# Performance work log

Hardware: AMD Instinct MI355X
Metric: run time of the kernel (lower is better)

Reference implementation:

```python
import jax, jax.numpy as jnp
from jax import lax

D_MODEL = 2048
BATCH = 4
SEQ = 2048
DEPTH = 2

N_MIXERS = 2
ATTN_HEAD_DIM = 64
ATTN_Q_HEADS = D_MODEL // ATTN_HEAD_DIM
ATTN_KV_HEADS = 8
ATTN_GROUP = ATTN_Q_HEADS // ATTN_KV_HEADS
WINDOW = 128
ATTN_BLOCK = 128
ROPE_THETA = 10000.0
ATTN_QKV_W = (ATTN_Q_HEADS + 2 * ATTN_KV_HEADS) * ATTN_HEAD_DIM
MLSTM_HEADS = 4
MLSTM_DV = D_MODEL // MLSTM_HEADS
MLSTM_DK = MLSTM_DV // 2
MLSTM_CHUNK = 64
MLSTM_QK_W = MLSTM_HEADS * MLSTM_DK
MLSTM_V_W = MLSTM_HEADS * MLSTM_DV
MLSTM_IN_W = 2 * MLSTM_QK_W + 2 * MLSTM_V_W + 4 * MLSTM_HEADS
D_FF = 4 * D_MODEL
DEEPNORM_ALPHA = (2.0 * DEPTH) ** 0.25
DEEPNORM_BETA = (8.0 * DEPTH) ** -0.25
LN_EPS = 1e-5
HEAD_NORM_EPS = 1e-6


def layer_norm(x, g, b):
    xf = x.astype(jnp.float32)
    mu = jnp.mean(xf, axis=-1, keepdims=True)
    var = jnp.mean(jnp.square(xf - mu), axis=-1, keepdims=True)
    y = (xf - mu) * lax.rsqrt(var + LN_EPS)
    return (y * g.astype(jnp.float32) + b.astype(jnp.float32)).astype(x.dtype)


def rope_cos_sin(positions):
    inv_freq = 1.0 / (ROPE_THETA ** (jnp.arange(0, ATTN_HEAD_DIM, 2, dtype=jnp.float32) / ATTN_HEAD_DIM))
    ang = positions.astype(jnp.float32)[..., None] * inv_freq
    ang = jnp.concatenate([ang, ang], axis=-1)
    return jnp.cos(ang), jnp.sin(ang)


def apply_rope(t, cos, sin):
    t1, t2 = jnp.split(t, 2, axis=-1)
    rot = jnp.concatenate([-t2, t1], axis=-1)
    return (t * cos + rot * sin).astype(t.dtype)


def windowed_gqa_sink(h, positions, w_qkv, b_qkv, sink, w_o, b_o):
    B, S, _ = h.shape
    nb = S // ATTN_BLOCK
    proj = h @ w_qkv + b_qkv
    q, k, v = jnp.split(proj, [ATTN_Q_HEADS * ATTN_HEAD_DIM,
                               (ATTN_Q_HEADS + ATTN_KV_HEADS) * ATTN_HEAD_DIM], axis=-1)
    q = q.reshape(B, S, ATTN_KV_HEADS, ATTN_GROUP, ATTN_HEAD_DIM)
    k = k.reshape(B, S, ATTN_KV_HEADS, ATTN_HEAD_DIM)
    v = v.reshape(B, S, ATTN_KV_HEADS, ATTN_HEAD_DIM)
    cos, sin = rope_cos_sin(positions)
    q = apply_rope(q, cos[:, :, None, None, :], sin[:, :, None, None, :])
    k = apply_rope(k, cos[:, :, None, :], sin[:, :, None, :])
    qb = q.reshape(B, nb, ATTN_BLOCK, ATTN_KV_HEADS, ATTN_GROUP, ATTN_HEAD_DIM)
    pad = ((0, 0), (ATTN_BLOCK, ATTN_BLOCK), (0, 0), (0, 0))
    kp = jnp.pad(k, pad).reshape(B, nb + 2, ATTN_BLOCK, ATTN_KV_HEADS, ATTN_HEAD_DIM)
    vp = jnp.pad(v, pad).reshape(B, nb + 2, ATTN_BLOCK, ATTN_KV_HEADS, ATTN_HEAD_DIM)
    kw = jnp.concatenate([kp[:, :-2], kp[:, 1:-1], kp[:, 2:]], axis=2)
    vw = jnp.concatenate([vp[:, :-2], vp[:, 1:-1], vp[:, 2:]], axis=2)
    s = jnp.einsum('bnqhgd,bnkhd->bnhgqk', qb, kw).astype(jnp.float32) * (ATTN_HEAD_DIM ** -0.5)
    blk = jnp.arange(nb)[:, None, None] * ATTN_BLOCK
    qpos = blk + jnp.arange(ATTN_BLOCK)[None, :, None]
    kpos = blk - ATTN_BLOCK + jnp.arange(3 * ATTN_BLOCK)[None, None, :]
    valid = (jnp.abs(kpos - qpos) <= WINDOW) & (kpos >= 0) & (kpos < S)
    s = jnp.where(valid[None, :, None, None], s, -jnp.inf)
    sk = sink.astype(jnp.float32).reshape(1, 1, ATTN_KV_HEADS, ATTN_GROUP, 1, 1)
    m = jnp.maximum(jnp.max(s, axis=-1, keepdims=True), sk)
    p = jnp.exp(s - m)
    p = p / (jnp.sum(p, axis=-1, keepdims=True) + jnp.exp(sk - m))
    o = jnp.einsum('bnhgqk,bnkhd->bnqhgd', p.astype(vw.dtype), vw)
    o = o.reshape(B, S, ATTN_Q_HEADS * ATTN_HEAD_DIM)
    return o @ w_o + b_o


def mlstm_chunkwise(q, k, v, log_i, log_f):
    Z, S, H, _ = q.shape
    L = MLSTM_CHUNK
    nc = S // L
    def to_chunks(t):
        t = t.reshape((Z, nc, L) + t.shape[2:])
        return jnp.moveaxis(jnp.swapaxes(t, 2, 3), 1, 0)
    qc, kc, vc = to_chunks(q), to_chunks(k), to_chunks(v)
    lic, lfc = to_chunks(log_i), to_chunks(log_f)
    tril = jnp.tril(jnp.ones((L, L), dtype=bool))

    def body(carry, inp):
        C, n, m = carry
        qq, kk, vv, li, lf = inp
        g = jnp.cumsum(lf, axis=-1)
        G = g[..., -1]
        a = g + m[..., None]
        Dm = g[..., :, None] - g[..., None, :] + li[..., None, :]
        Dm = jnp.where(tril, Dm, -jnp.inf)
        m_t = jnp.maximum(a, jnp.max(Dm, axis=-1))
        ea = jnp.exp(a - m_t)
        sc = jnp.einsum('zhtd,zhsd->zhts', qq, kk) * jnp.exp(Dm - m_t[..., None])
        num = ea[..., None] * jnp.einsum('zhtd,zhdv->zhtv', qq, C) + jnp.einsum('zhts,zhsv->zhtv', sc, vv)
        den = ea * jnp.einsum('zhtd,zhd->zht', qq, n) + jnp.sum(sc, axis=-1)
        hh = num / jnp.maximum(jnp.abs(den), jnp.exp(-m_t))[..., None]
        w_log = G[..., None] - g + li
        m_new = jnp.maximum(G + m, jnp.max(w_log, axis=-1))
        decay = jnp.exp(G + m - m_new)
        w = jnp.exp(w_log - m_new[..., None])
        C_new = decay[..., None, None] * C + jnp.einsum('zhs,zhsd,zhsv->zhdv', w, kk, vv)
        n_new = decay[..., None] * n + jnp.einsum('zhs,zhsd->zhd', w, kk)
        return (C_new, n_new, m_new), hh

    init = (jnp.zeros((Z, H, MLSTM_DK, MLSTM_DV), jnp.float32),
            jnp.zeros((Z, H, MLSTM_DK), jnp.float32),
            jnp.full((Z, H), -1e30, jnp.float32))
    _, hs = lax.scan(body, init, (qc, kc, vc, lic, lfc))
    hs = jnp.swapaxes(jnp.moveaxis(hs, 0, 1), 2, 3)
    return hs.reshape(Z, S, H, MLSTM_DV)


def bidir_mlstm(h, w_in, b_in, norm_w, w_o, b_o):
    B, S, _ = h.shape
    proj = h @ w_in + b_in
    q, k, v, o, gates = jnp.split(proj, [MLSTM_QK_W, 2 * MLSTM_QK_W, 2 * MLSTM_QK_W + MLSTM_V_W,
                                         2 * MLSTM_QK_W + 2 * MLSTM_V_W], axis=-1)
    f32 = jnp.float32
    q = q.astype(f32).reshape(B, S, MLSTM_HEADS, MLSTM_DK) * (MLSTM_DK ** -0.5)
    k = k.astype(f32).reshape(B, S, MLSTM_HEADS, MLSTM_DK)
    v = v.astype(f32).reshape(B, S, MLSTM_HEADS, MLSTM_DV)
    gates = gates.astype(f32).reshape(B, S, 4, MLSTM_HEADS)
    both = lambda fw, bw: jnp.concatenate([fw, jnp.flip(bw, axis=1)], axis=0)
    log_i = both(gates[:, :, 0], gates[:, :, 2])
    log_f = jax.nn.log_sigmoid(both(gates[:, :, 1], gates[:, :, 3]))
    hz = mlstm_chunkwise(both(q, q), both(k, k), both(v, v), log_i, log_f)
    hsum = hz[:B] + jnp.flip(hz[B:], axis=1)
    mu = jnp.mean(hsum, axis=-1, keepdims=True)
    var = jnp.mean(jnp.square(hsum - mu), axis=-1, keepdims=True)
    hn = (hsum - mu) * lax.rsqrt(var + HEAD_NORM_EPS)
    hn = hn * norm_w.astype(f32).reshape(MLSTM_HEADS, MLSTM_DV)
    y = jax.nn.sigmoid(o.astype(f32)) * hn.reshape(B, S, MLSTM_V_W)
    return y.astype(h.dtype) @ w_o + b_o


def sq_relu_mlp(h, w1, b1, w2, b2):
    u = jnp.square(jax.nn.relu(h @ w1 + b1))
    return u @ w2 + b2


def setup_inputs(seed: int = 0) -> dict:
    key = jax.random.key(seed)
    ks = jax.random.split(key, 24)
    n_attn = (DEPTH + 1) // N_MIXERS
    n_ml = DEPTH // N_MIXERS
    f32 = jnp.float32
    def w(k, shape, fan_in, gain=1.0):
        return jax.random.normal(k, shape, f32) * (gain * fan_in ** -0.5)
    def small(k, shape, s=0.02):
        return jax.random.normal(k, shape, f32) * s
    x = jax.random.normal(ks[0], (BATCH, SEQ, D_MODEL), f32)
    c = jax.random.normal(ks[1], (BATCH, D_MODEL), f32)
    positions = jnp.broadcast_to(jnp.arange(SEQ, dtype=jnp.int32)[None, :], (BATCH, SEQ))
    attn_w_qkv = w(ks[2], (n_attn, D_MODEL, ATTN_QKV_W), D_MODEL)
    attn_b_qkv = small(ks[3], (n_attn, ATTN_QKV_W))
    attn_sink = jax.random.normal(ks[4], (n_attn, ATTN_Q_HEADS), f32)
    attn_w_o = w(ks[5], (n_attn, ATTN_Q_HEADS * ATTN_HEAD_DIM, D_MODEL), ATTN_Q_HEADS * ATTN_HEAD_DIM, DEEPNORM_BETA)
    attn_b_o = small(ks[6], (n_attn, D_MODEL))
    mlstm_w_in = w(ks[7], (n_ml, D_MODEL, MLSTM_IN_W), D_MODEL)
    f_bias = jnp.linspace(3.0, 6.0, MLSTM_HEADS, dtype=f32)
    gate_bias = jnp.zeros((4, MLSTM_HEADS), f32).at[1].set(f_bias).at[3].set(f_bias)
    base_bias = jnp.concatenate([jnp.zeros((MLSTM_IN_W - 4 * MLSTM_HEADS,), f32), gate_bias.reshape(-1)])
    mlstm_b_in = small(ks[8], (n_ml, MLSTM_IN_W), 0.1) + base_bias
    mlstm_norm_w = 1.0 + small(ks[9], (n_ml, MLSTM_V_W))
    mlstm_w_o = w(ks[10], (n_ml, MLSTM_V_W, D_MODEL), MLSTM_V_W, DEEPNORM_BETA)
    mlstm_b_o = small(ks[11], (n_ml, D_MODEL))
    mod_w = w(ks[12], (DEPTH, D_MODEL, 6 * D_MODEL), D_MODEL, 0.5)
    mod_b = small(ks[13], (DEPTH, 6 * D_MODEL))
    mlp_w1 = w(ks[14], (DEPTH, D_MODEL, D_FF), D_MODEL)
    mlp_b1 = small(ks[15], (DEPTH, D_FF))
    mlp_w2 = w(ks[16], (DEPTH, D_FF, D_MODEL), D_FF, DEEPNORM_BETA)
    mlp_b2 = small(ks[17], (DEPTH, D_MODEL))
    ln_mix_g = 1.0 + small(ks[18], (DEPTH, D_MODEL))
    ln_mix_b = small(ks[19], (DEPTH, D_MODEL))
    ln_mlp_g = 1.0 + small(ks[20], (DEPTH, D_MODEL))
    ln_mlp_b = small(ks[21], (DEPTH, D_MODEL))
    return {'x': x, 'c': c, 'positions': positions,
            'attn_w_qkv': attn_w_qkv, 'attn_b_qkv': attn_b_qkv, 'attn_sink': attn_sink,
            'attn_w_o': attn_w_o, 'attn_b_o': attn_b_o,
            'mlstm_w_in': mlstm_w_in, 'mlstm_b_in': mlstm_b_in, 'mlstm_norm_w': mlstm_norm_w,
            'mlstm_w_o': mlstm_w_o, 'mlstm_b_o': mlstm_b_o,
            'mod_w': mod_w, 'mod_b': mod_b,
            'mlp_w1': mlp_w1, 'mlp_b1': mlp_b1, 'mlp_w2': mlp_w2, 'mlp_b2': mlp_b2,
            'ln_mix_g': ln_mix_g, 'ln_mix_b': ln_mix_b, 'ln_mlp_g': ln_mlp_g, 'ln_mlp_b': ln_mlp_b}


def reference(x, c, positions, attn_w_qkv, attn_b_qkv, attn_sink, attn_w_o, attn_b_o,
              mlstm_w_in, mlstm_b_in, mlstm_norm_w, mlstm_w_o, mlstm_b_o,
              mod_w, mod_b, mlp_w1, mlp_b1, mlp_w2, mlp_b2,
              ln_mix_g, ln_mix_b, ln_mlp_g, ln_mlp_b):
    c_act = jax.nn.silu(c)
    for i in range(DEPTH):
        mod = c_act @ mod_w[i] + mod_b[i]
        sh_m, sc_m, g_m, sh_f, sc_f, g_f = jnp.split(mod, 6, axis=-1)
        hmix = x * (1.0 + sc_m[:, None, :]) + sh_m[:, None, :]
        j = i // N_MIXERS
        if i % N_MIXERS == 0:
            y = windowed_gqa_sink(hmix, positions, attn_w_qkv[j], attn_b_qkv[j], attn_sink[j],
                                  attn_w_o[j], attn_b_o[j])
        else:
            y = bidir_mlstm(hmix, mlstm_w_in[j], mlstm_b_in[j], mlstm_norm_w[j],
# ... rest of the reference not shown
```

## Files before the change

### kernel.hip

```cpp
#include <hip/hip_runtime.h>
#include <hip/hip_cooperative_groups.h>
#include <cstdio>
#include <cstdint>
#include <cmath>

constexpr int D = 2048, BATCH = 4, SEQ = 2048, M = BATCH * SEQ;
constexpr int QKV_W = 3072, NQH = 32, NKVH = 8;
constexpr int ML_H = 4, ML_DV = 512, ML_DK = 256, ML_IN = 6160, ML_INP = 6144;
constexpr int DFF = 8192;
constexpr float ALPHA = 1.4142135623730951f;
constexpr float LN_EPS = 1e-5f, HN_EPS = 1e-6f;
constexpr float LOG2E = 1.4426950408889634f;
constexpr float QSCALE = 0.125f * LOG2E;
constexpr int NWAVES = 8, NTHREADS = 512;

namespace pg8 {
#define PG8_LAS __attribute__((address_space(3)))
typedef unsigned short bf16_t;
typedef short bf16x8 __attribute__((ext_vector_type(8)));
typedef float f32x4 __attribute__((ext_vector_type(4)));
typedef unsigned u32x4 __attribute__((ext_vector_type(4)));
constexpr int BM = 256, BK = 64, HALF = 128, HTB = HALF * BK * 2  , STAGE_BYTES = 8 * HTB, NXCD = 8, WGM = 8;

__host__ __device__ __forceinline__ int lds_byte(int r, int c) { const int st = (r >> 4) * 2 + (c >> 5), rr = r & 15, cc = c & 31, ob = rr * 64 + cc * 2; return st * 1024 + (ob ^ (((ob >> 9) & 1) << 5)); }
// ... 353 lines not shown
#pragma unroll
        for (int j = 0; j < 8; ++j) { const int col = 4 * (64 * j + lane);
            v[j] = v[j] * rstd * *(const f32x4*)(g + col) + *(const f32x4*)(bta + col);
            *(f32x4*)(xo + (size_t)row * D + col) = v[j];
            if (HAS_H) { const float* mr = modl + (size_t)b * 6 * D;
                v[j] = v[j] * (*(const f32x4*)(mr + sc_off + col) + 1.0f) + *(const f32x4*)(mr + sh_off + col);
                v2u o; o.x = pk2(v[j][0], v[j][1]); o.y = pk2(v[j][2], v[j][3]);
                *(v2u*)(h + (size_t)row * D + col) = o; } }
        if (GATES) {
            float* gates = (float*)(a.ws + WS_GATES); const float* b_in = a.in[I_MBIN];
            float mine = 0.f;
#pragma unroll 1
            for (int gi = 0; gi < 16; ++gi) { float acc = 0.f;
#pragma unroll
                for (int j = 0; j < 8; ++j) { const f32x4 w = *(const LAS f32x4*)(wgt + gi * D + 4 * (64 * j + lane)); acc += (v[j][0] * w[0] + v[j][1] * w[1]) + (v[j][2] * w[2] + v[j][3] * w[3]); }
                acc = wave_sum(acc); if (lane == gi) mine = acc; }
            if (lane < 16) gates[(size_t)row * 16 + lane] = mine + b_in[ML_INP + lane];
        }
    }
    if (GATES) __syncthreads();
}

__device__ __forceinline__ void phase_headnorm(const Args& a) {
    const int tid = threadIdx.x, lane = tid & 63, wave = __builtin_amdgcn_readfirstlane(tid >> 6), G = gridDim.x;
    const bf16* hz = (const bf16*)(a.ws + WS_HZ); const bf16* proj = (const bf16*)(a.ws + WS_BIG); bf16* ym = (bf16*)(a.ws + WS_AO); const float* nw = a.in[I_MNW];
    const int gw = blockIdx.x * NWAVES + wave, NGW = G * NWAVES;
    for (int it = gw; it < M * ML_H; it += NGW) {
        const int row = it >> 2, hh = it & 3; const size_t off = (size_t)row * D + hh * ML_DV + lane * 8;
        const v4u f = *(const v4u*)(hz + off), bw = *(const v4u*)(hz + MD + off), ov = *(const v4u*)(proj + (size_t)row * ML_INP + 4096 + hh * ML_DV + lane * 8);
        float v[8]; float s = 0.f;
#pragma unroll
        for (int e = 0; e < 4; ++e) { v[2 * e] = bflo(f[e]) + bflo(bw[e]); v[2 * e + 1] = bfhi(f[e]) + bfhi(bw[e]); s += v[2 * e] + v[2 * e + 1]; }
        const float mean = wave_sum(s) * (1.f / ML_DV); float s2 = 0.f;
#pragma unroll
        for (int e = 0; e < 8; ++e) { v[e] -= mean; s2 += v[e] * v[e]; }
        const float rstd = 1.0f / sqrtf(wave_sum(s2) * (1.f / ML_DV) + HN_EPS);
        const f32x4 w0 = *(const f32x4*)(nw + hh * ML_DV + lane * 8), w1 = *(const f32x4*)(nw + hh * ML_DV + lane * 8 + 4);
        float y[8];
#pragma unroll
        for (int e = 0; e < 8; ++e) { const float og = (e & 1) ? bfhi(ov[e >> 1]) : bflo(ov[e >> 1]); const float wv = e < 4 ? w0[e] : w1[e - 4];
            y[e] = (1.f / (1.f + __expf(-og))) * (v[e] * rstd * wv); }
        v4u o; o.x = pk2(y[0], y[1]); o.y = pk2(y[2], y[3]); o.z = pk2(y[4], y[5]); o.w = pk2(y[6], y[7]);
        *(v4u*)(ym + off) = o;
    }
}

typedef short bf16x8_t __attribute__((ext_vector_type(8)));
typedef short s16x4_t __attribute__((ext_vector_type(4)));
typedef float f32x16 __attribute__((ext_vector_type(16)));
constexpr int AT_KCS = 6160, AT_VDS = 24640, AT_K = 0, AT_V = 8 * AT_KCS, AT_WS = AT_V + 2 * AT_VDS;
static_assert(AT_WS + NWAVES * 64 * 4 <= LDS_BYTES, "attention LDS");
__device__ __forceinline__ int crow(int r, int hi) { return (r & 3) + 8 * (r >> 2) + 4 * hi; }
__device__ __forceinline__ s16x4_t lds_tr16(const LAS unsigned char* p) { return __builtin_bit_cast(s16x4_t, __builtin_amdgcn_ds_read_tr16_b64_v4i16((LAS s16x4_t*)p)); }
__device__ __forceinline__ unsigned cvtpk(float lo, float hi) { unsigned r; asm volatile("v_cvt_pk_bf16_f32 %0, %1, %2" : "=v"(r) : "v"(lo), "v"(hi)); return r; }

__device__ __forceinline__ void phase_attn(const Args& a, LAS unsigned char* lds) {
    const int tid = threadIdx.x, lane = tid & 63, r32 = lane & 31, hi = lane >> 5, wid = __builtin_amdgcn_readfirstlane(tid >> 6), G = gridDim.x;
    const bf16* qkv = (const bf16*)(a.ws + WS_BIG); bf16* O = (bf16*)(a.ws + WS_AO); const float* sink = a.in[I_ASINK];
    LAS float* wsf = (LAS float*)(lds + AT_WS) + wid * 64;
    const LAS unsigned char* kfrag0 = lds + AT_K + hi * AT_KCS + r32 * 16;
    const LAS unsigned char* vfrag0 = lds + AT_V + ((lane >> 4) & 1) * 32 + (lane & 3) * 8 + (4 * hi + ((lane & 15) >> 2)) * 64;
    for (int u = blockIdx.x; u < BATCH * NKVH * (SEQ / 128); u += G) {
        const int kvh = u & 7, nb = (u >> 3) & 15, b = u >> 7, blk = nb * 128;
        __syncthreads();
#pragma unroll
        for (int i = 0; i < 6; ++i) {
            const int p = i * NTHREADS + tid, key = p >> 3, c = p & 7, kpos = blk - 128 + key;
            v4u kv = (v4u){0u, 0u, 0u, 0u}, vv = (v4u){0u, 0u, 0u, 0u};
            if ((unsigned)kpos < (unsigned)SEQ) { const bf16* src = qkv + ((size_t)b * SEQ + kpos) * QKV_W + 2048 + kvh * 64 + c * 8; kv = *(const v4u*)src; vv = *(const v4u*)(src + 512); }
            *(LAS v4u*)(lds + AT_K + c * AT_KCS + key * 16) = kv;
            *(LAS v4u*)(lds + AT_V + (c >> 2) * AT_VDS + key * 64 + (c & 3) * 16) = vv;
        }
        __syncthreads();
        const int hq = kvh * 4 + (wid >> 1);
        const float sink2 = sink[hq] * LOG2E;
        for (int sbi = 0; sbi < 2; ++sbi) {
            const int sb = 2 * (wid & 1) + sbi, qo = 32 * sb, tlo = sb >> 1;
            const bf16* qrow = qkv + ((size_t)b * SEQ + blk + qo + r32) * QKV_W + hq * 64 + hi * 8;
            bf16x8_t qr[4];
#pragma unroll
            for (int d0 = 0; d0 < 4; ++d0) qr[d0] = *(const bf16x8_t*)(qrow + d0 * 16);
            float m = sink2, l = hi ? 0.f : 1.f;
            f32x16 o0 = {}, o1 = {};
            for (int kt = tlo; kt < tlo + 5; ++kt) {
                f32x16 p0 = {}, p1 = {};
                const LAS unsigned char* kb = kfrag0 + kt * 1024;
#pragma unroll
                for (int d0 = 0; d0 < 4; ++d0) {
                    const bf16x8_t k0 = *(const LAS bf16x8_t*)(kb + d0 * 2 * AT_KCS), k1 = *(const LAS bf16x8_t*)(kb + d0 * 2 * AT_KCS + 512);
                    p0 = __builtin_amdgcn_mfma_f32_32x32x16_bf16(k0, qr[d0], p0, 0, 0, 0);
                    p1 = __builtin_amdgcn_mfma_f32_32x32x16_bf16(k1, qr[d0], p1, 0, 0, 0);
                }
                const int dbase = 64 * kt - 128 - qo - r32 + 4 * hi, pbase = blk - 128 + 64 * kt + 4 * hi;
                float rm = -1e30f;
#pragma unroll
                for (int r = 0; r < 16; ++r) {
                    const int cr = (r & 3) + 8 * (r >> 2), d0_ = dbase + cr, d1_ = d0_ + 32, kp0 = pbase + cr, kp1 = kp0 + 32;
                    const bool v0 = (d0_ <= 128) && (d0_ >= -128) && ((unsigned)kp0 < (unsigned)SEQ), v1 = (d1_ <= 128) && (d1_ >= -128) && ((unsigned)kp1 < (unsigned)SEQ);
                    p0[r] = v0 ? p0[r] : -1e30f; p1[r] = v1 ? p1[r] : -1e30f;
                    rm = fmaxf(rm, fmaxf(p0[r], p1[r]));
                }
                rm = fmaxf(rm, __shfl_xor(rm, 32));
                const float mn = fmaxf(m, rm), f = __builtin_amdgcn_exp2f(m - mn);
                m = mn;
                float ps = 0.f;
#pragma unroll
                for (int r = 0; r < 16; ++r) { p0[r] = __builtin_amdgcn_exp2f(p0[r] - mn); p1[r] = __builtin_amdgcn_exp2f(p1[r] - mn); ps += p0[r] + p1[r]; }
                l = l * f + ps;
                if (hi == 0) wsf[r32] = f;
                LDS_WAIT(); asm volatile("" ::: "memory");
#pragma unroll
                for (int r = 0; r < 16; ++r) { const float fr_ = wsf[crow(r, hi)]; o0[r] *= fr_; o1[r] *= fr_; }
                asm volatile("" ::: "memory");
                v4u pw[4];
#pragma unroll
                for (int s = 0; s < 2; ++s) {
                    pw[s] = (v4u){cvtpk(p0[8 * s], p0[8 * s + 1]), cvtpk(p0[8 * s + 2], p0[8 * s + 3]), cvtpk(p0[8 * s + 4], p0[8 * s + 5]), cvtpk(p0[8 * s + 6], p0[8 * s + 7])};
                    pw[2 + s] = (v4u){cvtpk(p1[8 * s], p1[8 * s + 1]), cvtpk(p1[8 * s + 2], p1[8 * s + 3]), cvtpk(p1[8 * s + 4], p1[8 * s + 5]), cvtpk(p1[8 * s + 6], p1[8 * s + 7])};
                }
                const LAS unsigned char* vb = vfrag0 + kt * 4096;
#pragma unroll
                for (int ks = 0; ks < 4; ++ks) {
                    const s16x4_t a0 = lds_tr16(vb + ks * 1024), a1 = lds_tr16(vb + ks * 1024 + 512), c0 = lds_tr16(vb + AT_VDS + ks * 1024), c1 = lds_tr16(vb + AT_VDS + ks * 1024 + 512);
                    const bf16x8_t vf0 = (bf16x8_t){a0[0], a0[1], a0[2], a0[3], a1[0], a1[1], a1[2], a1[3]}, vf1 = (bf16x8_t){c0[0], c0[1], c0[2], c0[3], c1[0], c1[1], c1[2], c1[3]};
                    const bf16x8_t pa = __builtin_bit_cast(bf16x8_t, pw[ks]);
                    o0 = __builtin_amdgcn_mfma_f32_32x32x16_bf16(pa, vf0, o0, 0, 0, 0);
                    o1 = __builtin_amdgcn_mfma_f32_32x32x16_bf16(pa, vf1, o1, 0, 0, 0);
                }
            }
            l += __shfl_xor(l, 32);
            if (hi == 0) wsf[32 + r32] = l;
            LDS_WAIT(); asm volatile("" ::: "memory");
            bf16* orow = O + ((size_t)b * SEQ + blk + qo) * D + hq * 64 + r32;
#pragma unroll
            for (int r = 0; r < 16; ++r) { const float il = 1.0f / wsf[32 + crow(r, hi)]; const int q = crow(r, hi);
                orow[(size_t)q * D] = (bf16)f2bf(o0[r] * il); orow[(size_t)q * D + 32] = (bf16)f2bf(o1[r] * il); }
            asm volatile("" ::: "memory");
        }
    }
}

typedef float f32x4_t __attribute__((ext_vector_type(4)));
constexpr int NSEQ = 2 * BATCH * ML_H;
constexpr size_t GT_B = 0, GT_M = (size_t)NSEQ * SEQ * 4, GT_T = 2 * GT_M, GT_C = 3 * GT_M;
static_assert(GT_C + NSEQ * 32 * 2 * 4 <= 3 * MiB, "gate tables");

__device__ __forceinline__ void phase_mlstm_pre(const Args& a) {
    const int tid = threadIdx.x, lane = tid & 63, wave = __builtin_amdgcn_readfirstlane(tid >> 6), G = gridDim.x;
    const float* gates = (const float*)(a.ws + WS_GATES);
    unsigned char* gt = a.ws + WS_GTAB;
    const int gw = blockIdx.x * NWAVES + wave;
    if (gw < NSEQ) {
        const int seq = gw, h = seq & 3, b = (seq >> 2) & 3, dir = seq >> 4;
        float* TB = (float*)(gt + GT_B) + (size_t)seq * SEQ; float* TM = (float*)(gt + GT_M) + (size_t)seq * SEQ; float* TT = (float*)(gt + GT_T) + (size_t)seq * SEQ; float* TC = (float*)(gt + GT_C) + (size_t)seq * 64;
        float mc = -1e30f;
        for (int cc = 0; cc < 32; ++cc) {
            const int c = dir ? 31 - cc : cc, t = c * 64 + (dir ? 63 - lane : lane);
            const float* gr = gates + ((size_t)b * SEQ + t) * 16;
            const float li = gr[(dir ? 8 : 0) + h], fp = gr[(dir ? 12 : 4) + h];
            float g = fminf(fp, 0.f) - log1pf(expf(-fabsf(fp)));
#pragma unroll
            for (int o = 1; o < 64; o <<= 1) { const float v = __shfl_up(g, o); if (lane >= o) g += v; }
            const float bb = li - g; float pm = bb;
#pragma unroll
            for (int o = 1; o < 64; o <<= 1) { const float v = __shfl_up(pm, o); if (lane >= o) pm = fmaxf(pm, v); }
            const float Mx = fmaxf(mc, pm);
            TB[t] = bb; TM[t] = Mx; TT[t] = g + Mx;
            const float Gs = __shfl(g, 63), Ml = __shfl(Mx, 63);
            if (lane == 0) { TC[c * 2] = mc; TC[c * 2 + 1] = Ml; }
            mc = Gs + Ml;
        }
    }
    const bf16* proj = (const bf16*)(a.ws + WS_BIG); float* Sg = (float*)(a.ws + WS_S);
    const int c16 = lane & 15, q4 = lane >> 4, tt = wave >> 1, st0 = 2 * (wave & 1);
    for (int it = blockIdx.x; it < BATCH * ML_H * 32; it += G) {
        const int c = it & 31, h = (it >> 5) & 3, b = it >> 7;
        const bf16* qp = proj + ((size_t)b * SEQ + c * 64 + tt * 16 + c16) * ML_INP + h * ML_DK + q4 * 8;
        const bf16* kp0 = proj + ((size_t)b * SEQ + c * 64 + st0 * 16 + c16) * ML_INP + 1024 + h * ML_DK + q4 * 8;
        const bf16* kp1 = kp0 + (size_t)16 * ML_INP;
        f32x4_t acc0 = {}, acc1 = {};
#pragma unroll
        for (int ks = 0; ks < 8; ++ks) {
            const bf16x8_t af = *(const bf16x8_t*)(qp + ks * 32), b0 = *(const bf16x8_t*)(kp0 + ks * 32), b1 = *(const bf16x8_t*)(kp1 + ks * 32);
            acc0 = __builtin_amdgcn_mfma_f32_16x16x32_bf16(af, b0, acc0, 0, 0, 0);
            acc1 = __builtin_amdgcn_mfma_f32_16x16x32_bf16(af, b1, acc1, 0, 0, 0);
        }
        float* sp = Sg + (size_t)it * 4096 + (size_t)(tt * 16 + 4 * q4) * 64 + st0 * 16 + c16;
#pragma unroll
        for (int r = 0; r < 4; ++r) { sp[r * 64] = acc0[r]; sp[r * 64 + 16] = acc1[r]; }
    }
}

constexpr int ML_QST = 528, ML_VST = 176, ML_SST = 144;
constexpr int ML_QS = 0, ML_KS = ML_QS + 64 * ML_QST, ML_VS = ML_KS + 64 * ML_QST, ML_VW = ML_VS + 64 * ML_VST, ML_SC = ML_VW + 64 * ML_VST, ML_CT = ML_SC + 64 * ML_SST, ML_SCAL = ML_CT + 80 * ML_QST;
static_assert(ML_SCAL + 4 * 64 * 4 <= LDS_BYTES, "mLSTM LDS");
__device__ __forceinline__ void phase_mlstm_scan(const Args& a, LAS unsigned char* lds) {
    const int tid = threadIdx.x, lane = tid & 63, wave = __builtin_amdgcn_readfirstlane(tid >> 6), G = gridDim.x;
    const int c16 = lane & 15, q4 = lane >> 4;
    const bf16* proj = (const bf16*)(a.ws + WS_BIG); const float* Sg = (const float*)(a.ws + WS_S); bf16* hz = (bf16*)(a.ws + WS_HZ);
    const unsigned char* gt = a.ws + WS_GTAB;
    LAS float* s_ea = (LAS float*)(lds + ML_SCAL); LAS float* s_emt = s_ea + 64;
    for (int item = blockIdx.x; item < NSEQ * 8; item += G) {
        const int sl = item & 7, seq = item >> 3, h = seq & 3, b = (seq >> 2) & 3, dir = seq >> 4;
        const float* TB = (const float*)(gt + GT_B) + (size_t)seq * SEQ; const float* TM = (const float*)(gt + GT_M) + (size_t)seq * SEQ; const float* TT = (const float*)(gt + GT_T) + (size_t)seq * SEQ; const float* TC = (const float*)(gt + GT_C) + (size_t)seq * 64;
        __syncthreads();
        for (int i = tid; i < 80 * ML_QST / 16; i += NTHREADS) *(LAS v4u*)(lds + ML_CT + i * 16) = (v4u){0u, 0u, 0u, 0u};
        f32x4_t cacc[2][5];
#pragma unroll
        for (int i = 0; i < 2; ++i)
#pragma unroll
            for (int j = 0; j < 5; ++j) cacc[i][j] = (f32x4_t){0.f, 0.f, 0.f, 0.f};
        for (int cc = 0; cc < 32; ++cc) {
            const int c = dir ? 31 - cc : cc; const size_t row0 = (size_t)b * SEQ + c * 64;
            const float mc = TC[c * 2], Mlast = TC[c * 2 + 1];
#pragma unroll
            for (int i = 0; i < 4; ++i) { const int p = i * NTHREADS + tid, r = p >> 5, ch = p & 31;
                const bf16* src = proj + (row0 + r) * ML_INP + h * ML_DK + ch * 8;
                *(LAS v4u*)(lds + ML_QS + r * ML_QST + ch * 16) = *(const v4u*)src;
                *(LAS v4u*)(lds + ML_KS + r * ML_QST + ch * 16) = *(const v4u*)(src + 1024); }
            { const int r = tid >> 3, ch = tid & 7;
              const v4u vv = *(const v4u*)(proj + (row0 + r) * ML_INP + 2048 + h * ML_DV + sl * 64 + ch * 8);
              const float w = expf(TB[c * 64 + r] - Mlast);
              *(LAS v4u*)(lds + ML_VS + r * ML_VST + ch * 16) = vv;
              v4u ws_; ws_.x = pk2(bflo(vv.x) * w, bfhi(vv.x) * w); ws_.y = pk2(bflo(vv.y) * w, bfhi(vv.y) * w); ws_.z = pk2(bflo(vv.z) * w, bfhi(vv.z) * w); ws_.w = pk2(bflo(vv.w) * w, bfhi(vv.w) * w);
              *(LAS v4u*)(lds + ML_VW + r * ML_VST + ch * 16) = ws_;
              if (ch == 0) { *(LAS v4u*)(lds + ML_VS + r * ML_VST + 128) = (v4u){0x3f80u, 0u, 0u, 0u}; *(LAS v4u*)(lds + ML_VS + r * ML_VST + 144) = (v4u){0u, 0u, 0u, 0u};
                             *(LAS v4u*)(lds + ML_VW + r * ML_VST + 128) = (v4u){f2bf(w), 0u, 0u, 0u}; *(LAS v4u*)(lds + ML_VW + r * ML_VST + 144) = (v4u){0u, 0u, 0u, 0u}; } }
            { const int t = tid >> 3, s0 = (tid & 7) * 8;
              const float* sp = Sg + ((size_t)((b * ML_H + h) * 32 + c)) * 4096 + t * 64 + s0;
              const f32x4_t sa = *(const f32x4_t*)sp, sb = *(const f32x4_t*)(sp + 4), ba = *(const f32x4_t*)(TB + c * 64 + s0), bb = *(const f32x4_t*)(TB + c * 64 + s0 + 4);
              const float Mt = TM[c * 64 + t]; float e[8];
#pragma unroll
              for (int j = 0; j < 8; ++j) { const int s = s0 + j; const bool ok = dir ? (s >= t) : (s <= t); const float sv = j < 4 ? sa[j] : sb[j - 4], bv = j < 4 ? ba[j] : bb[j - 4];
                  e[j] = ok ? sv * __expf(bv - Mt) : 0.f; }
              v4u o; o.x = pk2(e[0], e[1]); o.y = pk2(e[2], e[3]); o.z = pk2(e[4], e[5]); o.w = pk2(e[6], e[7]);
              *(LAS v4u*)(lds + ML_SC + t * ML_SST + s0 * 2) = o; }
            if (tid < 64) { s_ea[tid] = expf(mc - TM[c * 64 + tid]); s_emt[tid] = expf(-TT[c * 64 + tid]); }
            const float decay = expf(mc - Mlast);
            __syncthreads();
            {
                const int tt = wave >> 1, j0 = 2 * (wave & 1);
                f32x4_t ai[3], aa[3];
#pragma unroll
                for (int j = 0; j < 3; ++j) { ai[j] = (f32x4_t){0.f, 0.f, 0.f, 0.f}; aa[j] = (f32x4_t){0.f, 0.f, 0.f, 0.f}; }
                const LAS unsigned char* qa = lds + ML_QS + (tt * 16 + c16) * ML_QST + q4 * 16;
                const LAS unsigned char* cb0 = lds + ML_CT + (j0 * 16 + c16) * ML_QST + q4 * 16;
                const LAS unsigned char* cb2 = lds + ML_CT + (64 + c16) * ML_QST + q4 * 16;
#pragma unroll
                for (int ks = 0; ks < 8; ++ks) {
                    const bf16x8_t af = *(const LAS bf16x8_t*)(qa + ks * 64);
                    const bf16x8_t b0 = *(const LAS bf16x8_t*)(cb0 + ks * 64), b1 = *(const LAS bf16x8_t*)(cb0 + 16 * ML_QST + ks * 64), b2 = *(const LAS bf16x8_t*)(cb2 + ks * 64);
                    ai[0] = __builtin_amdgcn_mfma_f32_16x16x32_bf16(af, b0, ai[0], 0, 0, 0);
                    ai[1] = __builtin_amdgcn_mfma_f32_16x16x32_bf16(af, b1, ai[1], 0, 0, 0);
                    ai[2] = __builtin_amdgcn_mfma_f32_16x16x32_bf16(af, b2, ai[2], 0, 0, 0);
                }
                const LAS unsigned char* sa_ = lds + ML_SC + (tt * 16 + c16) * ML_SST + q4 * 16;
                const LAS unsigned char* vt = lds + ML_VS + (8 * q4 + (c16 >> 2)) * ML_VST + (c16 & 3) * 8;
#pragma unroll
                for (int ks = 0; ks < 2; ++ks) {
                    const bf16x8_t af = *(const LAS bf16x8_t*)(sa_ + ks * 64);
#pragma unroll
                    for (int j = 0; j < 3; ++j) { const int dvt = j < 2 ? j0 + j : 4;
                        const s16x4_t x0 = lds_tr16(vt + ks * 32 * ML_VST + dvt * 32), x1 = lds_tr16(vt + (ks * 32 + 4) * ML_VST + dvt * 32);
                        const bf16x8_t bf_ = (bf16x8_t){x0[0], x0[1], x0[2], x0[3], x1[0], x1[1], x1[2], x1[3]};
                        aa[j] = __builtin_amdgcn_mfma_f32_16x16x32_bf16(af, bf_, aa[j], 0, 0, 0); }
                }
                bf16* op = hz + (size_t)dir * MD + (row0 + tt * 16 + 4 * q4) * D + h * ML_DV + sl * 64 + j0 * 16 + c16;
#pragma unroll
                for (int r = 0; r < 4; ++r) { const int t = tt * 16 + 4 * q4 + r; const float ea = s_ea[t], emt = s_emt[t];
                    const float den = __shfl(ea * ai[2][r] + aa[2][r], lane & 48);
                    const float inv = 1.0f / fmaxf(fabsf(den), emt);
                    op[(size_t)r * D] = (bf16)f2bf((ea * ai[0][r] + aa[0][r]) * inv); op[(size_t)r * D + 16] = (bf16)f2bf((ea * ai[1][r] + aa[1][r]) * inv); }
            }
            {
#pragma unroll
                for (int i = 0; i < 2; ++i)
#pragma unroll
                    for (int j = 0; j < 5; ++j) cacc[i][j] = cacc[i][j] * decay;
                const LAS unsigned char* kt_ = lds + ML_KS + (8 * q4 + (c16 >> 2)) * ML_QST + (wave * 32 + (c16 & 3) * 4) * 2;
                const LAS unsigned char* vt = lds + ML_VW + (8 * q4 + (c16 >> 2)) * ML_VST + (c16 & 3) * 8;
#pragma unroll
                for (int ks = 0; ks < 2; ++ks) {
                    bf16x8_t af[2];
#pragma unroll
                    for (int i = 0; i < 2; ++i) { const s16x4_t x0 = lds_tr16(kt_ + ks * 32 * ML_QST + i * 32), x1 = lds_tr16(kt_ + (ks * 32 + 4) * ML_QST + i * 32);
                        af[i] = (bf16x8_t){x0[0], x0[1], x0[2], x0[3], x1[0], x1[1], x1[2], x1[3]}; }
#pragma unroll
                    for (int j = 0; j < 5; ++j) { const s16x4_t x0 = lds_tr16(vt + ks * 32 * ML_VST + j * 32), x1 = lds_tr16(vt + (ks * 32 + 4) * ML_VST + j * 32);
                        const bf16x8_t bf_ = (bf16x8_t){x0[0], x0[1], x0[2], x0[3], x1[0], x1[1], x1[2], x1[3]};
                        cacc[0][j] = __builtin_amdgcn_mfma_f32_16x16x32_bf16(af[0], bf_, cacc[0][j], 0, 0, 0);
                        cacc[1][j] = __builtin_amdgcn_mfma_f32_16x16x32_bf16(af[1], bf_, cacc[1][j], 0, 0, 0); }
                }
            }
            __syncthreads();
#pragma unroll
            for (int i = 0; i < 2; ++i)
#pragma unroll
                for (int j = 0; j < 5; ++j) { v2u o; o.x = pk2(cacc[i][j][0], cacc[i][j][1]); o.y = pk2(cacc[i][j][2], cacc[i][j][3]);
                    *(LAS v2u*)(lds + ML_CT + (j * 16 + c16) * ML_QST + (wave * 32 + i * 16 + 4 * q4) * 2) = o; }
        }
    }
}

namespace cg = cooperative_groups;
__global__ void __launch_bounds__(NTHREADS, 2) mega(Args a) {
    extern __shared__ __attribute__((aligned(16))) unsigned char lds_raw[];
    LAS unsigned char* lds = (LAS unsigned char*)lds_raw;
    cg::grid_group grid = cg::this_grid();
    const int lo = a.ph_lo, hi = a.ph_hi, G = gridDim.x;
#define IN(k) (lo <= (k) && (k) < hi)
#define SEAM(k) do { if (IN(k) && IN((k) + 1)) grid.sync(); } while (0)
    unsigned char* ws = a.ws;
    const float* mod0 = (const float*)(ws + WS_MOD); const float* mod1 = mod0 + (size_t)BATCH * 6 * D;
    bf16* Hb = (bf16*)(ws + WS_H); bf16* BIG = (bf16*)(ws + WS_BIG); bf16* AO = (bf16*)(ws + WS_AO);
    float* Z = (float*)(ws + WS_Z); float* X1 = (float*)(ws + WS_X1); float* X2 = (float*)(ws + WS_X2);

    if (IN(0)) { phase_mod(a, lds); } SEAM(0);
    if (IN(1)) { phase_prep(a, lds); } SEAM(1);
    if (IN(2)) {
        pg8::Gemm g{Hb, (const bf16*)(ws + WS_WQKV), M, QKV_W, D}; pg8::StaticOrder S; S.init(M, QKV_W, G, (int)blockIdx.x);
        pg8::EpiQKV E{BIG, QKV_W, a.in[I_ABQKV], (const float*)(ws + WS_COS), (const float*)(ws + WS_SIN), 8, 10, QSCALE};
        pg8::gemm_phase<pg8::EpiQKV, pg8::StaticOrder, true, true>(lds, g, S, E);
    } SEAM(2);
    if (IN(3)) { phase_attn(a, lds); } SEAM(3);
    if (IN(4)) {
        pg8::Gemm g{AO, (const bf16*)(ws + WS_WO), M, D, D}; pg8::StaticOrder S; S.init(M, D, G, (int)blockIdx.x);
        pg8::EpiRes E{Z, D, a.in[I_ABO], a.in[I_X], mod0 + 2 * D, 6 * D, SEQ / 256, ALPHA};
        pg8::gemm_phase<pg8::EpiRes, pg8::StaticOrder, true, true>(lds, g, S, E);
    } SEAM(4);
    if (IN(5)) { phase_ln<true, false>(a, lds, Z, a.in[I_LNMG], a.in[I_LNMB], X1, mod0, 3 * D, 4 * D); } SEAM(5);
    if (IN(6)) {
        pg8::Gemm g{Hb, (const bf16*)(ws + WS_W1), M, DFF, D}; pg8::StaticOrder S; S.init(M, DFF, G, (int)blockIdx.x);
        pg8::EpiBf16<1> E{BIG, DFF, a.in[I_B1], 0, 1.f};
        pg8::gemm_phase<pg8::EpiBf16<1>, pg8::StaticOrder, true, true>(lds, g, S, E);
    } SEAM(6);
    if (IN(7)) {
        pg8::Gemm g{BIG, (const bf16*)(ws + WS_W2), M, D, DFF}; pg8::StaticOrder S; S.init(M, D, G, (int)blockIdx.x);
        pg8::EpiRes E{Z, D, a.in[I_B2], X1, mod0 + 5 * D, 6 * D, SEQ / 256, ALPHA};
        pg8::gemm_phase<pg8::EpiRes, pg8::StaticOrder, true, true>(lds, g, S, E);
    } SEAM(7);
    if (IN(8)) { phase_ln<true, true>(a, lds, Z, a.in[I_LNFG], a.in[I_LNFB], X2, mod1, 0, D); } SEAM(8);
    if (IN(9)) {
        pg8::Gemm g{Hb, (const bf16*)(ws + WS_WIN), M, ML_INP, D}; pg8::StaticOrder S; S.init(M, ML_INP, G, (int)blockIdx.x);
        pg8::EpiBf16<0> E{BIG, ML_INP, a.in[I_MBIN], 4, 0.0625f};
        pg8::gemm_phase<pg8::EpiBf16<0>, pg8::StaticOrder, true, true>(lds, g, S, E);
    } SEAM(9);
    if (IN(10)) { phase_mlstm_pre(a); } SEAM(10);
    if (IN(11)) { phase_mlstm_scan(a, lds); } SEAM(11);
    if (IN(12)) { phase_headnorm(a); } SEAM(12);
    if (IN(13)) {
        pg8::Gemm g{AO, (const bf16*)(ws + WS_WMO), M, D, D}; pg8::StaticOrder S; S.init(M, D, G, (int)blockIdx.x);
        pg8::EpiRes E{Z, D, a.in[I_MBO], X2, mod1 + 2 * D, 6 * D, SEQ / 256, ALPHA};
        pg8::gemm_phase<pg8::EpiRes, pg8::StaticOrder, true, true>(lds, g, S, E);
    } SEAM(13);
    if (IN(14)) { phase_ln<true, false>(a, lds, Z, a.in[I_LNMG] + D, a.in[I_LNMB] + D, X1, mod1, 3 * D, 4 * D); } SEAM(14);
    if (IN(15)) {
        pg8::Gemm g{Hb, (const bf16*)(ws + WS_W1) + (size_t)DFF * D, M, DFF, D}; pg8::StaticOrder S; S.init(M, DFF, G, (int)blockIdx.x);
        pg8::EpiBf16<1> E{BIG, DFF, a.in[I_B1] + DFF, 0, 1.f};
        pg8::gemm_phase<pg8::EpiBf16<1>, pg8::StaticOrder, true, true>(lds, g, S, E);
    } SEAM(15);
    if (IN(16)) {
        pg8::Gemm g{BIG, (const bf16*)(ws + WS_W2) + (size_t)D * DFF, M, D, DFF}; pg8::StaticOrder S; S.init(M, D, G, (int)blockIdx.x);
        pg8::EpiRes E{Z, D, a.in[I_B2] + D, X1, mod1 + 5 * D, 6 * D, SEQ / 256, ALPHA};
        pg8::gemm_phase<pg8::EpiRes, pg8::StaticOrder, true, true>(lds, g, S, E);
    } SEAM(16);
    if (IN(17)) { phase_ln<false, false>(a, lds, Z, a.in[I_LNFG] + D, a.in[I_LNFB] + D, a.out, nullptr, 0, 0); }
#undef IN
#undef SEAM
}

extern "C" void kernel_launch(void* const* d_in, const int* in_sizes, int n_in, void* d_out, int out_size, void* d_ws, size_t ws_size, hipStream_t stream) {
    static int grid = 0;
    if (grid == 0) {
        if (n_in != 23 || ws_size < WS_END) { fprintf(stderr, "kernel_launch: need 23 inputs and %zu bytes of workspace; got %d, %zu\n", (size_t)WS_END, n_in, ws_size); grid = -1; return; }
        int dev = 0, cus = 0, per_cu = 0;
        hipGetDevice(&dev); hipDeviceGetAttribute(&cus, hipDeviceAttributeMultiprocessorCount, dev);
        if (hipFuncSetAttribute((const void*)mega, hipFuncAttributeMaxDynamicSharedMemorySize, LDS_BYTES) != hipSuccess) { fprintf(stderr, "kernel_launch: hipFuncSetAttribute failed\n"); grid = -1; return; }
        hipOccupancyMaxActiveBlocksPerMultiprocessor(&per_cu, (const void*)mega, NTHREADS, LDS_BYTES);
        (void)hipGetLastError();
        if (per_cu < 1) { fprintf(stderr, "kernel_launch: occupancy query says %d blocks per CU\n", per_cu); per_cu = 1; }
        grid = cus * per_cu;
    }
    if (grid < 0) return;
    Args a{};
    for (int i = 0; i < 23; ++i) a.in[i] = (const float*)d_in[i];
    a.out = (float*)d_out; a.ws = (unsigned char*)d_ws;
    a.ph_lo = 0; a.ph_hi = 18;
    void* kargs[] = {&a};
    const hipError_t e = hipLaunchCooperativeKernel((const void*)mega, dim3(grid), dim3(NTHREADS), kargs, LDS_BYTES, stream);
    if (e != hipSuccess) fprintf(stderr, "kernel_launch: cooperative launch failed: %s (grid %d)\n", hipGetErrorString(e), grid);
}
```

Before: 2.473 ms.

## Replace cooperative grid.sync with hierarchical per-XCD atomic barrier

Replaces the cooperative-groups grid sync at most phase seams with a custom two-level barrier. Blocks first arrive on a per-XCD counter, then one leader per XCD arrives on a top-level counter, with spin timeouts as a safety net. The goal is to reduce cross-die atomic contention and per-barrier latency across the 17 seams. It also adds a compile-time per-phase repeat table (default 1) for profiling, and a memset of the control region before every launch, which adds a small host-side operation and carries hang or race risk if counts are wrong.

```diff
diff --git a/kernel.hip b/kernel.hip
--- a/kernel.hip
+++ b/kernel.hip
@@ -679,69 +679,147 @@
     }
 }
 
+constexpr int CW_BAR = 4096;
+constexpr int MISC_OFF = LDS_BYTES - 64;
+#define XB_TMO      128
+#define XB_XCNT(j)  (256  + 64 * (j))
+#define XB_XSUB(j)  (1280 + 64 * (j))
+#define XB_XGEN(j)  (2304 + 64 * (j))
+#define XB_TOP      3328
+#define XB_TOPGEN   3392
+#define XCD_BAR_WORDS 3456
+#define XB_SPIN_CAP (1u << 18)
+
+__device__ __forceinline__ unsigned xb_ld(unsigned* p)              { return __hip_atomic_load(p, __ATOMIC_RELAXED, __HIP_MEMORY_SCOPE_AGENT); }
+__device__ __forceinline__ unsigned xb_add(unsigned* p, unsigned v) { return __hip_atomic_fetch_add(p, v, __ATOMIC_RELAXED, __HIP_MEMORY_SCOPE_AGENT); }
+__device__ __forceinline__ unsigned xb_xcc_id() { return (unsigned)__builtin_amdgcn_s_getreg((3 << 11) | 20) & 0xFu; }
+#define XB_SPIN(cond, bar) do { unsigned _sp = 0; while (cond) { __builtin_amdgcn_s_sleep(1); \
+    if ((++_sp & 255u) == 0u) { if (xb_ld(&(bar)[XB_TMO])) break; if (_sp > XB_SPIN_CAP) { atomicAdd(&(bar)[XB_TMO], 1u); break; } } } } while (0)
+
+struct XcdBarrier {
+    unsigned* bar; unsigned x;
+    volatile LAS unsigned* st;
+};
+
+__device__ __forceinline__ XcdBarrier xcd_barrier_post(unsigned* bar, volatile LAS unsigned* st) {
+    XcdBarrier b; b.bar = bar; b.x = xb_xcc_id(); b.st = st;
+    if (threadIdx.x == 0) (void)xb_add(&bar[XB_XCNT(b.x)], 1u);
+    return b;
+}
+__device__ __forceinline__ void xcd_barrier_complete(unsigned* bar, unsigned x, unsigned& nloc, unsigned& nx) {
+    const unsigned G = gridDim.x * gridDim.y * gridDim.z;
+    unsigned sum, cnt, mine, sp = 0u;
+    for (;;) {
+        sum = 0u; cnt = 0u; mine = 0u;
+#pragma unroll
+        for (unsigned j = 0; j < 16; ++j) { const unsigned c = xb_ld(&bar[XB_XCNT(j)]); sum += c; cnt += (c > 0u) ? 1u : 0u; mine = (j == x) ? c : mine; }
+        if (sum == G) break;
+        __builtin_amdgcn_s_sleep(1);
+        if ((++sp & 255u) == 0u) { if (xb_ld(&bar[XB_TMO])) break; if (sp > XB_SPIN_CAP) { atomicAdd(&bar[XB_TMO], 1u); break; } }
+    }
+    nloc = mine > 0u ? mine : 1u; nx = cnt > 0u ? cnt : 1u;
+}
+
+__device__ __forceinline__ void xcd_barrier(const XcdBarrier& b) {
+    asm volatile("s_waitcnt vmcnt(0)" ::: "memory");
+    __syncthreads();
+    if (threadIdx.x == 0) {
+        unsigned* bar = b.bar;
+        __builtin_amdgcn_s_waitcnt(0);
+        unsigned nloc = b.st[0], nx = b.st[1];
+        if (nloc == 0u) { xcd_barrier_complete(bar, b.x, nloc, nx); b.st[0] = nloc; b.st[1] = nx; }
+        const unsigned old = xb_add(&bar[XB_XSUB(b.x)], 1u);
+        const unsigned gen = old / nloc;
+        if (old + 1u == (gen + 1u) * nloc) {
+            __builtin_amdgcn_fence(__ATOMIC_RELEASE, "agent");
+            asm volatile("s_waitcnt vmcnt(0)" ::: "memory");
+            const unsigned og = xb_add(&bar[XB_TOP], 1u);
+            const unsigned tg = og / nx;
+            if (og + 1u == (tg + 1u) * nx) xb_add(&bar[XB_TOPGEN], 1u);
+            else XB_SPIN(xb_ld(&bar[XB_TOPGEN]) == tg, bar);
+            __builtin_amdgcn_fence(__ATOMIC_ACQUIRE, "agent");
+            xb_add(&bar[XB_XGEN(b.x)], 1u);
+            asm volatile("s_waitcnt vmcnt(0)" ::: "memory");
+        } else {
+            XB_SPIN(xb_ld(&bar[XB_XGEN(b.x)]) == gen, bar);
+            __builtin_amdgcn_fence(__ATOMIC_ACQUIRE, "agent");
+            asm volatile("s_waitcnt vmcnt(0)" ::: "memory");
+        }
+    }
+    __syncthreads();
+}
+
 namespace cg = cooperative_groups;
+#ifndef REP_TABLE
+#define REP_TABLE {1,1,1,1,1,1,1,1,1,1,1,1,1,1,1,1,1,1}
+#endif
+__device__ constexpr int kRep[18] = REP_TABLE;
 __global__ void __launch_bounds__(NTHREADS, 2) mega(Args a) {
     extern __shared__ __attribute__((aligned(16))) unsigned char lds_raw[];
     LAS unsigned char* lds = (LAS unsigned char*)lds_raw;
     cg::grid_group grid = cg::this_grid();
     const int lo = a.ph_lo, hi = a.ph_hi, G = gridDim.x;
 #define IN(k) (lo <= (k) && (k) < hi)
-#define SEAM(k) do { if (IN(k) && IN((k) + 1)) grid.sync(); } while (0)
+    volatile LAS unsigned* misc = (volatile LAS unsigned*)(lds + MISC_OFF);
+    if (threadIdx.x < 2) misc[threadIdx.x] = 0u;
+    __syncthreads();
+    const XcdBarrier xbar = xcd_barrier_post((unsigned*)(a.ws + WS_CTL) + CW_BAR, misc);
+#define SEAM(k) do { if (IN(k) && IN((k) + 1)) { if ((k) == 0) grid.sync(); else xcd_barrier(xbar); } } while (0)
     unsigned char* ws = a.ws;
     const float* mod0 = (const float*)(ws + WS_MOD); const float* mod1 = mod0 + (size_t)BATCH * 6 * D;
     bf16* Hb = (bf16*)(ws + WS_H); bf16* BIG = (bf16*)(ws + WS_BIG); bf16* AO = (bf16*)(ws + WS_AO);
     float* Z = (float*)(ws + WS_Z); float* X1 = (float*)(ws + WS_X1); float* X2 = (float*)(ws + WS_X2);
 
-    if (IN(0)) { phase_mod(a, lds); } SEAM(0);
-    if (IN(1)) { phase_prep(a, lds); } SEAM(1);
-    if (IN(2)) {
+    if (IN(0)) for (int rep_ = 0; rep_ < kRep[0]; ++rep_) { phase_mod(a, lds); } SEAM(0);
+    if (IN(1)) for (int rep_ = 0; rep_ < kRep[1]; ++rep_) { phase_prep(a, lds); } SEAM(1);
+    if (IN(2)) for (int rep_ = 0; rep_ < kRep[2]; ++rep_) {
         pg8::Gemm g{Hb, (const bf16*)(ws + WS_WQKV), M, QKV_W, D}; pg8::StaticOrder S; S.init(M, QKV_W, G, (int)blockIdx.x);
         pg8::EpiQKV E{BIG, QKV_W, a.in[I_ABQKV], (const float*)(ws + WS_COS), (const float*)(ws + WS_SIN), 8, 10, QSCALE};
         pg8::gemm_phase<pg8::EpiQKV, pg8::StaticOrder, true, true>(lds, g, S, E);
     } SEAM(2);
-    if (IN(3)) { phase_attn(a, lds); } SEAM(3);
-    if (IN(4)) {
+    if (IN(3)) for (int rep_ = 0; rep_ < kRep[3]; ++rep_) { phase_attn(a, lds); } SEAM(3);
+    if (IN(4)) for (int rep_ = 0; rep_ < kRep[4]; ++rep_) {
         pg8::Gemm g{AO, (const bf16*)(ws + WS_WO), M, D, D}; pg8::StaticOrder S; S.init(M, D, G, (int)blockIdx.x);
         pg8::EpiRes E{Z, D, a.in[I_ABO], a.in[I_X], mod0 + 2 * D, 6 * D, SEQ / 256, ALPHA};
         pg8::gemm_phase<pg8::EpiRes, pg8::StaticOrder, true, true>(lds, g, S, E);
     } SEAM(4);
-    if (IN(5)) { phase_ln<true, false>(a, lds, Z, a.in[I_LNMG], a.in[I_LNMB], X1, mod0, 3 * D, 4 * D); } SEAM(5);
-    if (IN(6)) {
+    if (IN(5)) for (int rep_ = 0; rep_ < kRep[5]; ++rep_) { phase_ln<true, false>(a, lds, Z, a.in[I_LNMG], a.in[I_LNMB], X1, mod0, 3 * D, 4 * D); } SEAM(5);
+    if (IN(6)) for (int rep_ = 0; rep_ < kRep[6]; ++rep_) {
         pg8::Gemm g{Hb, (const bf16*)(ws + WS_W1), M, DFF, D}; pg8::StaticOrder S; S.init(M, DFF, G, (int)blockIdx.x);
         pg8::EpiBf16<1> E{BIG, DFF, a.in[I_B1], 0, 1.f};
         pg8::gemm_phase<pg8::EpiBf16<1>, pg8::StaticOrder, true, true>(lds, g, S, E);
     } SEAM(6);
-    if (IN(7)) {
+    if (IN(7)) for (int rep_ = 0; rep_ < kRep[7]; ++rep_) {
         pg8::Gemm g{BIG, (const bf16*)(ws + WS_W2), M, D, DFF}; pg8::StaticOrder S; S.init(M, D, G, (int)blockIdx.x);
         pg8::EpiRes E{Z, D, a.in[I_B2], X1, mod0 + 5 * D, 6 * D, SEQ / 256, ALPHA};
         pg8::gemm_phase<pg8::EpiRes, pg8::StaticOrder, true, true>(lds, g, S, E);
     } SEAM(7);
-    if (IN(8)) { phase_ln<true, true>(a, lds, Z, a.in[I_LNFG], a.in[I_LNFB], X2, mod1, 0, D); } SEAM(8);
-    if (IN(9)) {
+    if (IN(8)) for (int rep_ = 0; rep_ < kRep[8]; ++rep_) { phase_ln<true, true>(a, lds, Z, a.in[I_LNFG], a.in[I_LNFB], X2, mod1, 0, D); } SEAM(8);
+    if (IN(9)) for (int rep_ = 0; rep_ < kRep[9]; ++rep_) {
         pg8::Gemm g{Hb, (const bf16*)(ws + WS_WIN), M, ML_INP, D}; pg8::StaticOrder S; S.init(M, ML_INP, G, (int)blockIdx.x);
         pg8::EpiBf16<0> E{BIG, ML_INP, a.in[I_MBIN], 4, 0.0625f};
         pg8::gemm_phase<pg8::EpiBf16<0>, pg8::StaticOrder, true, true>(lds, g, S, E);
     } SEAM(9);
-    if (IN(10)) { phase_mlstm_pre(a); } SEAM(10);
-    if (IN(11)) { phase_mlstm_scan(a, lds); } SEAM(11);
-    if (IN(12)) { phase_headnorm(a); } SEAM(12);
-    if (IN(13)) {
+    if (IN(10)) for (int rep_ = 0; rep_ < kRep[10]; ++rep_) { phase_mlstm_pre(a); } SEAM(10);
+    if (IN(11)) for (int rep_ = 0; rep_ < kRep[11]; ++rep_) { phase_mlstm_scan(a, lds); } SEAM(11);
+    if (IN(12)) for (int rep_ = 0; rep_ < kRep[12]; ++rep_) { phase_headnorm(a); } SEAM(12);
+    if (IN(13)) for (int rep_ = 0; rep_ < kRep[13]; ++rep_) {
         pg8::Gemm g{AO, (const bf16*)(ws + WS_WMO), M, D, D}; pg8::StaticOrder S; S.init(M, D, G, (int)blockIdx.x);
         pg8::EpiRes E{Z, D, a.in[I_MBO], X2, mod1 + 2 * D, 6 * D, SEQ / 256, ALPHA};
         pg8::gemm_phase<pg8::EpiRes, pg8::StaticOrder, true, true>(lds, g, S, E);
     } SEAM(13);
-    if (IN(14)) { phase_ln<true, false>(a, lds, Z, a.in[I_LNMG] + D, a.in[I_LNMB] + D, X1, mod1, 3 * D, 4 * D); } SEAM(14);
-    if (IN(15)) {
+    if (IN(14)) for (int rep_ = 0; rep_ < kRep[14]; ++rep_) { phase_ln<true, false>(a, lds, Z, a.in[I_LNMG] + D, a.in[I_LNMB] + D, X1, mod1, 3 * D, 4 * D); } SEAM(14);
+    if (IN(15)) for (int rep_ = 0; rep_ < kRep[15]; ++rep_) {
         pg8::Gemm g{Hb, (const bf16*)(ws + WS_W1) + (size_t)DFF * D, M, DFF, D}; pg8::StaticOrder S; S.init(M, DFF, G, (int)blockIdx.x);
         pg8::EpiBf16<1> E{BIG, DFF, a.in[I_B1] + DFF, 0, 1.f};
         pg8::gemm_phase<pg8::EpiBf16<1>, pg8::StaticOrder, true, true>(lds, g, S, E);
     } SEAM(15);
-    if (IN(16)) {
+    if (IN(16)) for (int rep_ = 0; rep_ < kRep[16]; ++rep_) {
         pg8::Gemm g{BIG, (const bf16*)(ws + WS_W2) + (size_t)D * DFF, M, D, DFF}; pg8::StaticOrder S; S.init(M, D, G, (int)blockIdx.x);
         pg8::EpiRes E{Z, D, a.in[I_B2] + D, X1, mod1 + 5 * D, 6 * D, SEQ / 256, ALPHA};
         pg8::gemm_phase<pg8::EpiRes, pg8::StaticOrder, true, true>(lds, g, S, E);
     } SEAM(16);
-    if (IN(17)) { phase_ln<false, false>(a, lds, Z, a.in[I_LNFG] + D, a.in[I_LNFB] + D, a.out, nullptr, 0, 0); }
+    if (IN(17)) for (int rep_ = 0; rep_ < kRep[17]; ++rep_) { phase_ln<false, false>(a, lds, Z, a.in[I_LNFG] + D, a.in[I_LNFB] + D, a.out, nullptr, 0, 0); }
 #undef IN
 #undef SEAM
 }
@@ -762,6 +840,7 @@
     Args a{};
     for (int i = 0; i < 23; ++i) a.in[i] = (const float*)d_in[i];
     a.out = (float*)d_out; a.ws = (unsigned char*)d_ws;
+    if (hipMemsetAsync((char*)d_ws + WS_CTL, 0, 65536, stream) != hipSuccess) { fprintf(stderr, "kernel_launch: hipMemsetAsync failed\n"); return; }
     a.ph_lo = 0; a.ph_hi = 18;
     void* kargs[] = {&a};
     const hipError_t e = hipLaunchCooperativeKernel((const void*)mega, dim3(grid), dim3(NTHREADS), kargs, LDS_BYTES, stream);
```

Result: faster. 2.066 ms (-16.5%).
